# Kernel tuning notes

Measured on AMD Instinct MI355X. Metric: run time of the kernel, lower is better.

Reference implementation:

```python
"""Hybrid bidirectional encoder trunk: DEPTH layers, each one adaLN-modulated parallel mixer sub-layer.

Each layer: adaLN (shift/scale/gate from conditioning c) around a pre-RMSNorm. A single combined
input projection feeds three parallel token mixers at width 1024 each:
  A) bidirectional RG-LRU (Griffin) after a width-4 near-centred depthwise conv,
  B) bidirectional grouped-query attention with QK-RMSNorm and 2-D axial rotary positions,
     swept in 128-query blocks,
  C) short gated convolution y = B * conv3(C * x) (LFM2 style).
Every branch is multiplied by its own SiLU gate path (Mamba-style widening, no separate channel
mixer), projected to D_MODEL, merged by per-channel sigmoid gates computed from the normalised
input (one gate per branch), then passed through one output projection and added to the residual
stream through the adaLN gate.

Inputs:  x (BATCH, SEQ, D_MODEL) f32, c (BATCH, D_MODEL) f32, per-layer parameters stacked on a
leading DEPTH axis.  Output: (BATCH, SEQ, D_MODEL).
"""
import jax, jax.numpy as jnp
from jax import lax
import numpy as np

D_MODEL = 1024
BATCH = 2
SEQ = 16384
DEPTH = 2

GRID_W = 64
MIX_W = D_MODEL
EPS = 1e-6
D_RNN = MIX_W
RNN_BLOCKS = 4
RNN_BW = D_RNN // RNN_BLOCKS
CONV_A_W = 4
CONV_A_LEFT = 2
LRU_C = 8.0
N_HEADS = 8
N_KV = 2
HEAD_DIM = MIX_W // N_HEADS
GROUP = N_HEADS // N_KV
ROPE_THETA = 10000.0
Q_BLOCK = 128
D_CONV = MIX_W
CONV_C_W = 3
CONV_C_LEFT = 1
N_BRANCH = 3
IN_SIZES = (D_RNN, D_RNN,
            N_HEADS * HEAD_DIM, N_KV * HEAD_DIM, N_KV * HEAD_DIM, N_HEADS * HEAD_DIM,
            D_CONV, D_CONV, D_CONV, D_CONV,
            N_BRANCH * D_MODEL)
N_IN = sum(IN_SIZES)


def rms_norm(x, g):
    xf = x.astype(jnp.float32)
    y = xf * lax.rsqrt(jnp.mean(xf * xf, axis=-1, keepdims=True) + EPS)
    return (y * g.astype(jnp.float32)).astype(x.dtype)


def dwconv(x, w, left):
    K = w.shape[0]
    S = x.shape[1]
    xp = jnp.pad(x, ((0, 0), (left, K - 1 - left), (0, 0)))
    y = xp[:, 0:S] * w[0]
    for k in range(1, K):
        y = y + xp[:, k:k + S] * w[k]
    return y


def _combine(e1, e2):
    a1, b1 = e1
    a2, b2 = e2
    return a1 * a2, a2 * b1 + b2


def rg_lru_dir(x, w_r, b_r, w_i, b_i, lam, reverse):
    B_, S, _ = x.shape
    xb = x.reshape(B_, S, RNN_BLOCKS, RNN_BW)
    r = jax.nn.sigmoid(jnp.einsum('bsnc,ncd->bsnd', xb, w_r).reshape(B_, S, D_RNN) + b_r)
    i = jax.nn.sigmoid(jnp.einsum('bsnc,ncd->bsnd', xb, w_i).reshape(B_, S, D_RNN) + b_i)
    log_a = -LRU_C * r.astype(jnp.float32) * jax.nn.softplus(-lam.astype(jnp.float32))
    a = jnp.exp(log_a)
    u = jnp.sqrt(-jnp.expm1(2.0 * log_a)) * (i * x).astype(jnp.float32)
    _, h = lax.associative_scan(_combine, (a, u), axis=1, reverse=reverse)
    return h


def axial_rope_tables(S):
    rows = S // GRID_W
    row = jnp.repeat(jnp.arange(rows, dtype=jnp.float32), GRID_W)
    col = jnp.tile(jnp.arange(GRID_W, dtype=jnp.float32), rows)
    half = HEAD_DIM // 2
    inv = ROPE_THETA ** (-jnp.arange(0, half, 2, dtype=jnp.float32) / half)
    ang_r = row[:, None] * inv
    ang_c = col[:, None] * inv
    return jnp.cos(ang_r), jnp.sin(ang_r), jnp.cos(ang_c), jnp.sin(ang_c)


def rope_1d(x, cos, sin):
    f = x.shape[-1] // 2
    x1, x2 = x[..., :f], x[..., f:]
    cs = cos[None, :, None, :]
    sn = sin[None, :, None, :]
    return jnp.concatenate([x1 * cs - x2 * sn, x2 * cs + x1 * sn], axis=-1)


def apply_axial_rope(x, tabs):
    cos_r, sin_r, cos_c, sin_c = tabs
    half = HEAD_DIM // 2
    xf = x.astype(jnp.float32)
    y = jnp.concatenate([rope_1d(xf[..., :half], cos_r, sin_r),
                         rope_1d(xf[..., half:], cos_c, sin_c)], axis=-1)
    return y.astype(x.dtype)


def gqa_attention(q, k, v, q_g, k_g, tabs):
    B_, S, _ = q.shape
    q = q.reshape(B_, S, N_HEADS, HEAD_DIM)
    k = k.reshape(B_, S, N_KV, HEAD_DIM)
    v = v.reshape(B_, S, N_KV, HEAD_DIM)
    q = apply_axial_rope(rms_norm(q, q_g), tabs) * (HEAD_DIM ** -0.5)
    k = apply_axial_rope(rms_norm(k, k_g), tabs)
    qb = q.reshape(B_, S // Q_BLOCK, Q_BLOCK, N_KV, GROUP, HEAD_DIM).transpose(1, 0, 2, 3, 4, 5)

    def block(qi):
        s = jnp.einsum('bqkgd,bskd->bkgqs', qi, k).astype(jnp.float32)
        p = jax.nn.softmax(s, axis=-1).astype(v.dtype)
        return jnp.einsum('bkgqs,bskd->bqkgd', p, v)

    o = lax.map(block, qb)
    return o.transpose(1, 0, 2, 3, 4, 5).reshape(B_, S, N_HEADS * HEAD_DIM)


def setup_inputs(seed: int = 0) -> dict:
    key = jax.random.key(seed)
    ks = jax.random.split(key, 20)
    f32 = jnp.float32
    nrm = lambda k, shp, s: jax.random.normal(k, shp, f32) * s
    a8 = jax.random.uniform(ks[12], (DEPTH, 2, D_RNN), f32, minval=0.9, maxval=0.999)
    a = a8 ** (1.0 / LRU_C)
    lam = jnp.log(a) - jnp.log1p(-a)
    return {
        "x": nrm(ks[0], (BATCH, SEQ, D_MODEL), 1.0),
        "c": nrm(ks[1], (BATCH, D_MODEL), 1.0),
        "w_ada": nrm(ks[2], (DEPTH, D_MODEL, 3 * D_MODEL), 0.5 * D_MODEL ** -0.5),
        "b_ada": nrm(ks[3], (DEPTH, 3 * D_MODEL), 0.01),
        "norm_g": 1.0 + nrm(ks[4], (DEPTH, D_MODEL), 0.02),
        "w_in": nrm(ks[5], (DEPTH, D_MODEL, N_IN), D_MODEL ** -0.5),
        "conv_a_w": nrm(ks[6], (DEPTH, CONV_A_W, D_RNN), CONV_A_W ** -0.5),
        "conv_a_b": nrm(ks[7], (DEPTH, D_RNN), 0.01),
        "w_rg": nrm(ks[8], (DEPTH, 2, RNN_BLOCKS, RNN_BW, RNN_BW), RNN_BW ** -0.5),
        "b_rg": nrm(ks[9], (DEPTH, 2, D_RNN), 0.01),
        "w_ig": nrm(ks[10], (DEPTH, 2, RNN_BLOCKS, RNN_BW, RNN_BW), RNN_BW ** -0.5),
        "b_ig": nrm(ks[11], (DEPTH, 2, D_RNN), 0.01),
        "lru_lam": lam,
        "q_norm_g": 1.0 + nrm(ks[13], (DEPTH, HEAD_DIM), 0.02),
        "k_norm_g": 1.0 + nrm(ks[14], (DEPTH, HEAD_DIM), 0.02),
        "conv_c_w": nrm(ks[15], (DEPTH, CONV_C_W, D_CONV), CONV_C_W ** -0.5),
        "w_branch": nrm(ks[16], (DEPTH, N_BRANCH, MIX_W, D_MODEL), MIX_W ** -0.5),
        "w_out": nrm(ks[17], (DEPTH, D_MODEL, D_MODEL), D_MODEL ** -0.5),
    }


def reference(x, c, w_ada, b_ada, norm_g, w_in, conv_a_w, conv_a_b, w_rg, b_rg, w_ig, b_ig,
              lru_lam, q_norm_g, k_norm_g, conv_c_w, w_branch, w_out):
    B_, S, D = x.shape
    tabs = axial_rope_tables(S)
    offsets = [int(o) for o in np.cumsum(IN_SIZES)[:-1]]
    for l in range(DEPTH):
        mod = c @ w_ada[l] + b_ada[l]
        shift, scale, gate = jnp.split(mod, 3, axis=-1)
        h = rms_norm(x, norm_g[l]) * (1.0 + scale[:, None, :]) + shift[:, None, :]
        proj = h @ w_in[l]
        (xa, ga, q, k, v, gb, xc, bc, cc, gc, mg) = jnp.split(proj, offsets, axis=-1)

        ua = dwconv(xa, conv_a_w[l], CONV_A_LEFT) + conv_a_b[l]
        hf = rg_lru_dir(ua, w_rg[l, 0], b_rg[l, 0], w_ig[l, 0], b_ig[l, 0], lru_lam[l, 0], False)
        hb = rg_lru_dir(ua, w_rg[l, 1], b_rg[l, 1], w_ig[l, 1], b_ig[l, 1], lru_lam[l, 1], True)
        ya = (hf + hb).astype(x.dtype) * jax.nn.silu(ga)

        yb = gqa_attention(q, k, v, q_norm_g[l], k_norm_g[l], tabs) * jax.nn.silu(gb)

        yc = bc * dwconv(cc * xc, conv_c_w[l], CONV_C_LEFT) * jax.nn.silu(gc)

        br = jnp.stack([ya, yb, yc], axis=2)
        pb = jnp.einsum('bskw,kwd->bskd', br, w_branch[l])
        gates = jax.nn.sigmoid(mg).reshape(B_, S, N_BRANCH, D)
        merged = jnp.einsum('bskd,bskd->bsd', gates, pb)
        x = x + gate[:, None, :] * (merged @ w_out[l])
    return x
```

## Files before the change

### kernel.hip

```cpp
#include <hip/hip_runtime.h>
#include <hip/hip_cooperative_groups.h>
#include <hip/hip_bf16.h>
#include <cstdio>
#include <cstdint>
namespace cg = cooperative_groups;

#define LAS __attribute__((address_space(3)))
typedef unsigned short bf16_t;
typedef short bf16x8 __attribute__((ext_vector_type(8)));
typedef float f32x4 __attribute__((ext_vector_type(4)));
typedef float f32x2 __attribute__((ext_vector_type(2)));
typedef unsigned u32x4 __attribute__((ext_vector_type(4)));
typedef unsigned u32x2 __attribute__((ext_vector_type(2)));

constexpr int DM = 1024, SEQ = 16384, NBATCH = 2, DEPTH = 2, NIN = 11776;
constexpr int NPH_PER = 9, NPHASES = 1 + DEPTH * NBATCH * NPH_PER;
constexpr float EPS = 1e-6f;
constexpr float LOG2E = 1.4426950408889634f;

constexpr size_t MiB = 1u << 20;
constexpr size_t WS_MOD = 0;
constexpr size_t WS_ROPE = 64 * 1024;
constexpr size_t WS_SA = 1 * MiB, WS_SH = 2 * MiB, WS_CARRY = 3 * MiB;
constexpr size_t WS_WIN = 4 * MiB, WS_WG = 50 * MiB, WS_WBR = 54 * MiB, WS_WOUT = 66 * MiB;
constexpr size_t WS_H = 70 * MiB;
constexpr size_t WS_XA = 102 * MiB;
constexpr size_t WS_SGA = 134 * MiB;
constexpr size_t WS_Q = 166 * MiB;
constexpr size_t WS_K = 198 * MiB, WS_V = 206 * MiB;
constexpr size_t WS_SGB = 214 * MiB;
constexpr size_t WS_XC = 246 * MiB, WS_BC = 278 * MiB, WS_CC = 310 * MiB, WS_SGC = 342 * MiB;
constexpr size_t WS_LA = WS_XC, WS_U = WS_BC;
constexpr size_t WS_SMG = 374 * MiB;
constexpr size_t WS_YC = 470 * MiB;
constexpr size_t WS_END = 502 * MiB;
constexpr int LDS_BYTES = 131072 + 1024;

__device__ __forceinline__ float bf2f(bf16_t v) { return __uint_as_float((unsigned)v << 16); }
__device__ __forceinline__ unsigned f2bf(float f) { unsigned u = __float_as_uint(f); return (u + 0x7fffu + ((u >> 16) & 1u)) >> 16; }
__device__ __forceinline__ unsigned cvt_pk_bf16(float lo, float hi) { unsigned r; asm("v_cvt_pk_bf16_f32 %0, %1, %2" : "=v"(r) : "v"(lo), "v"(hi)); return r; }
__device__ __forceinline__ void unpack8(const u32x4 w, float (&f)[8]) {
#pragma unroll
    for (int i = 0; i < 4; ++i) { f[2 * i] = __uint_as_float(w[i] << 16); f[2 * i + 1] = __uint_as_float(w[i] & 0xffff0000u); }
}
__device__ __forceinline__ u32x4 pack8(const float (&f)[8]) {
    u32x4 w; w.x = cvt_pk_bf16(f[0], f[1]); w.y = cvt_pk_bf16(f[2], f[3]); w.z = cvt_pk_bf16(f[4], f[5]); w.w = cvt_pk_bf16(f[6], f[7]); return w;
}
__device__ __forceinline__ float sigmoidf_(float v) { return __builtin_amdgcn_rcpf(1.f + __expf(-v)); }
__device__ __forceinline__ float wave_sum(float v) {
#pragma unroll
    for (int o = 1; o < 64; o <<= 1) v += __shfl_xor(v, o);
    return v;
}
#define LDS_WAIT() asm volatile("s_waitcnt lgkmcnt(0)" ::: "memory")
#define VM_WAIT() asm volatile("s_waitcnt vmcnt(0)" ::: "memory")

namespace pg8 {
constexpr int BM = 256, BK = 64, HALF = 128, HTB = HALF * BK * 2, STAGE_BYTES = 8 * HTB, NXCD = 8, WGM = 8;
__device__ __forceinline__ int lds_byte(int r, int c) { const int st = (r >> 4) * 2 + (c >> 5), rr = r & 15, cc = c & 31, ob = rr * 64 + cc * 2; return st * 1024 + (ob ^ (((ob >> 9) & 1) << 5)); }
__device__ __forceinline__ void stage_rc(int b, int& R, int& C) { const int st = b / 1024, sb = b % 1024, swz = sb ^ (((sb >> 9) & 1) << 5); R = (st >> 1) * 16 + swz / 64; C = (st & 1) * 32 + (swz % 64) / 2; }
__device__ __forceinline__ int perm32(int rho) { const int n = rho >> 4, i = rho & 15; return 8 * (i >> 2) + 4 * n + (i & 3); }

struct Unit { int pm, pn, kk; };
struct Gemm { const bf16_t* A; const bf16_t* Bt; int lda, ldb, K; long a1, a2; };

struct StaticOrder {
    int nM, nN, nwg, G, c;
    __device__ void init(int M, int N, int G_, int c_) { nM = M / BM; nN = N / BM; nwg = nM * nN; G = G_; c = c_; }
    __device__ bool next(int i, Unit& u) const {
        const long L = (long)i * G + c; if (L >= nwg) return false;
        int wgid = (int)L; { const int q = nwg / NXCD, r = nwg % NXCD, xcd = wgid % NXCD, off = wgid / NXCD; wgid = (xcd < r ? xcd * (q + 1) : r * (q + 1) + (xcd - r) * q) + off; }
        const int nig = WGM * nN, gid = wgid / nig, fm = gid * WGM, gsz = (nM - fm) < WGM ? (nM - fm) : WGM;
        u.pm = fm + ((wgid % nig) % gsz); u.pn = (wgid % nig) / gsz; u.kk = 0; return true;
    }
};
struct BranchOrder {
    StaticOrder so;
    __device__ bool next(int i, Unit& u) const { const int ti = i / 3, kk = i - 3 * ti; if (!so.next(ti, u)) return false; u.kk = kk; return true; }
};

template <int MODE> __device__ __forceinline__ const char* unitA(const Gemm& g, const Unit& u) {
    const char* p = (const char*)g.A + (size_t)u.pm * BM * g.lda * 2;
    if (MODE == 1) p += (((u.pn >> 1) & 3) * 256) * 2;
    if (MODE == 2) p += (u.kk == 1 ? g.a1 : (u.kk == 2 ? g.a2 : 0l));
    return p;
}
template <int MODE> __device__ __forceinline__ const char* unitB(const Gemm& g, const Unit& u) {
    const char* p = (const char*)g.Bt + (size_t)u.pn * BM * g.ldb * 2;
    if (MODE == 2) p += (size_t)u.kk * 1024 * 1024 * 2;
    return p;
}

template <class Epi, class Sched, int MODE>
__device__ __forceinline__ void gemm_phase(LAS unsigned char* lds, const Gemm g, const Sched& S, const Epi& E, const int tid) {
    const int wid = __builtin_amdgcn_readfirstlane(tid >> 6), lane = tid & 63, wr = wid >> 2, wc = wid & 3, fr = lane & 15, fq = lane >> 4;
    const int K = g.K, nt = K / BK;
    unsigned voffA[2], voffB[2];
#pragma unroll
    for (int i = 0; i < 2; ++i) { int R, C; stage_rc(tid * 16 + i * 8192, R, C); const int Rb = (R & ~31) + perm32(R & 31);
        voffA[i] = (unsigned)(R * g.lda + C) * 2u; voffB[i] = (unsigned)(Rb * g.ldb + C) * 2u; }
    const size_t kstep = (size_t)(BK * 2);
    const size_t hstepA = (size_t)HALF * g.lda * 2, hstepB = (size_t)HALF * g.ldb * 2;
    const unsigned ldsw = (unsigned)wid * 1024u;
    const int aoff = lds_byte(wr * 64 + fr, fq * 8), boff = lds_byte(wc * 32 + fr, fq * 8);
#define PG8_SA(b, h) (((b) * 2 + (h)) * HTB)
#define PG8_SB(b, h) ((4 + (b) * 2 + (h)) * HTB)
// ... 250 lines not shown
  od = __builtin_amdgcn_mfma_f32_32x32x16_bf16(pa2, PK(l2, h2), od, 0, 0, 0);
  od = __builtin_amdgcn_mfma_f32_32x32x16_bf16(pa3, PK(l3, h3), od, 0, 0, 0);
#undef PK
}
__device__ __forceinline__ void pv_d0(f32x16* o, int vb, bf16x8 pa0, bf16x8 pa1, bf16x8 pa2, bf16x8 pa3) {
  pv_one<0>(o[0], vb, pa0, pa1, pa2, pa3); pv_one<1>(o[1], vb, pa0, pa1, pa2, pa3); pv_one<2>(o[2], vb, pa0, pa1, pa2, pa3); pv_one<3>(o[3], vb, pa0, pa1, pa2, pa3);
}
__device__ __forceinline__ void attn_dense_body(const bf16* Qb, const bf16* __restrict__ Kh, const bf16* __restrict__ Vh,
                                                bf16_t* Ob, const bf16_t* __restrict__ Gb, int seq, char* lds, const int tid) {
  const int wid = tid >> 6, lane = tid & 63, r32 = lane & 31, hi = lane >> 5;
  bf16* V_lds = (bf16*)lds; bf16* K_lds = (bf16*)(lds + 2 * SHM_V);
  float* ws = (float*)(lds + 2 * SHM_V + 2 * SHM_K) + wid * 64; float* li_l = ws; float* al_l = ws + 32;
  float m_reg = -1e30f, l_reg = 0; f32x16 o[4] = {}; bf16x8 qr[8];
  const bf16* Qw = Qb + (long)(wid * QBLK + r32) * LDQ + hi * 8;
#pragma unroll
  for (int d0 = 0; d0 < 8; ++d0) qr[d0] = *reinterpret_cast<const bf16x8*>(Qw + d0 * 16);
  const int sr = tid >> 4, sc = (tid & 15) * 8, vst0 = v_st(sr, sc), vst1 = v_st(32 + sr, sc);
  const int vb0 = (int)(uintptr_t)V_lds + v_rd_base(lane);
  struct { bf16x8 vs0, vs1, ks0, ks1; } sr_[2];
#define SLOAD(i, k0) do { sr_[i].vs0 = *reinterpret_cast<const bf16x8*>(&Vh[(long)((k0) + sr) * LDK + sc]); sr_[i].vs1 = *reinterpret_cast<const bf16x8*>(&Vh[(long)((k0) + 32 + sr) * LDK + sc]); \
    sr_[i].ks0 = *reinterpret_cast<const bf16x8*>(&Kh[(long)((k0) + sr) * LDK + sc]); sr_[i].ks1 = *reinterpret_cast<const bf16x8*>(&Kh[(long)((k0) + 32 + sr) * LDK + sc]); } while (0)
#define SWRITE(b, i) do { *(bf16x8*)((char*)V_lds + (b) * SHM_V + vst0) = sr_[i].vs0;          \
    *(bf16x8*)((char*)V_lds + (b) * SHM_V + vst1) = sr_[i].vs1; int kc = sc * 2;               \
    *(bf16x8*)((char*)K_lds + (b) * SHM_K + KSWZ(sr, kc)) = sr_[i].ks0;                       \
    *(bf16x8*)((char*)K_lds + (b) * SHM_K + KSWZ(32 + sr, kc)) = sr_[i].ks1; } while (0)
#define SWAIT() asm volatile("s_waitcnt vmcnt(4)" ::: "memory")
#define RESC(a) do { if (__any((a) < 1.f)) { if (hi == 0) al_l[r32] = (a); asm volatile("s_waitcnt lgkmcnt(0)" ::: "memory"); \
    for (int d = 0; d < 4; ++d) for (int r = 0; r < 16; ++r) o[d][r] *= al_l[crow(r, hi)]; } } while (0)
  f32x16 pA0, pA1, pB0, pB1; float mnA, mnB, alA, alB; bf16x8 pa0, pa1, pa2, pa3; const int NT = seq / KVBLK;
  constexpr int SE = 0, SO = 1;
  SLOAD(SE, 0); asm volatile("s_waitcnt vmcnt(0)" ::: "memory"); SWRITE(0, SE); __syncthreads();
  qkt(pA0, pA1, K_lds, qr, r32, hi); partialSM(pA0, pA1, m_reg, mnA, alA);
  SLOAD(SO, KVBLK); if (2 < NT) SLOAD(SE, 2 * KVBLK);
  SWAIT(); SWRITE(1, SO); __syncthreads();
#pragma nounroll
  for (int j = 1; j + 1 < NT; j += 2) {
    SBAR(); qkt(pB0, pB1, (bf16*)((char*)K_lds + SHM_K), qr, r32, hi);
    finishSM(pA0, pA1, alA, l_reg, pa0, pa1, pa2, pa3); SBAR();
    SLOAD(SO, (j + 2) * KVBLK); SBAR();
    pv_d0(o, vb0, pa0, pa1, pa2, pa3); partialSM(pB0, pB1, m_reg, mnB, alB);
    __syncthreads(); SWAIT(); SWRITE(0, SE);
    RESC(alB); __syncthreads();
    SBAR(); qkt(pA0, pA1, K_lds, qr, r32, hi);
    finishSM(pB0, pB1, alB, l_reg, pa0, pa1, pa2, pa3); SBAR();
    if (j + 3 < NT) SLOAD(SE, (j + 3) * KVBLK); SBAR();
    pv_d0(o, vb0 + (int)SHM_V, pa0, pa1, pa2, pa3); partialSM(pA0, pA1, m_reg, mnA, alA);
    __syncthreads(); SWAIT(); SWRITE(1, SO);
    RESC(alA); __syncthreads();
  }
  SBAR(); qkt(pB0, pB1, (bf16*)((char*)K_lds + SHM_K), qr, r32, hi);
  finishSM(pA0, pA1, alA, l_reg, pa0, pa1, pa2, pa3); SBAR();
  pv_d0(o, vb0, pa0, pa1, pa2, pa3); partialSM(pB0, pB1, m_reg, mnB, alB);
  __syncthreads(); RESC(alB);
  finishSM(pB0, pB1, alB, l_reg, pa0, pa1, pa2, pa3); SBAR();
  pv_d0(o, vb0 + (int)SHM_V, pa0, pa1, pa2, pa3);
  if (hi == 0) li_l[r32] = l_reg; asm volatile("s_waitcnt lgkmcnt(0)" ::: "memory");
  float rli[16];
#pragma unroll
  for (int r = 0; r < 16; ++r) rli[r] = __builtin_amdgcn_rcpf(li_l[crow(r, hi)]);
  __syncthreads();
  { bf16_t* stg = (bf16_t*)lds + wid * 4096;
#pragma unroll
    for (int r = 0; r < 16; ++r) { const int orow = crow(r, hi);
#pragma unroll
      for (int d0 = 0; d0 < 4; ++d0) stg[orow * 128 + d0 * 32 + r32] = (bf16_t)f2bf(o[d0][r] * rli[r]); }
    asm volatile("s_waitcnt lgkmcnt(0)" ::: "memory");
    bf16_t* Ow = Ob + (long)(wid * QBLK) * LDO; const bf16_t* Gw = Gb + (long)(wid * QBLK) * LDO;
#pragma unroll 2
    for (int i = 0; i < 8; ++i) { const int row = i * 4 + (lane >> 4), ch = lane & 15;
      float ov[8], gv[8]; unpack8(*(const u32x4*)(stg + row * 128 + ch * 8), ov); unpack8(*(const u32x4*)(Gw + (long)row * LDO + ch * 8), gv);
#pragma unroll
      for (int j = 0; j < 8; ++j) ov[j] *= gv[j];
      *(u32x4*)(Ow + (long)row * LDO + ch * 8) = pack8(ov); } }
  __syncthreads();
#undef SLOAD
#undef SWRITE
#undef SWAIT
#undef RESC
}
#undef KSWZ
#undef SBAR
}

#ifndef PHM
#define PHM 1023
#endif
struct Args { const float* in[18]; float* out; unsigned char* ws; int ph_lo, ph_hi; };
typedef const __attribute__((address_space(4))) Args* KArgs;
enum { I_X = 0, I_C, I_WADA, I_BADA, I_NORMG, I_WIN, I_CAW, I_CAB, I_WRG, I_BRG, I_WIG, I_BIG, I_LAM, I_QG, I_KG, I_CCW, I_WBR, I_WOUT };

__device__ __forceinline__ void transpose_item(const float* W, int ldw, bf16_t* dst, int ldd, LAS float* scr, int lane) {
#pragma unroll 8
    for (int i = 0; i < 32; ++i) { const int kk = 2 * i + (lane >> 5); scr[kk * 33 + (lane & 31)] = W[(size_t)kk * ldw + (lane & 31)]; }
    LDS_WAIT();
    const int c = lane & 7;
#pragma unroll
    for (int j = 0; j < 4; ++j) { const int n = (lane >> 3) + 8 * j; const LAS float* s = scr + (8 * c) * 33 + n;
        u32x4 o; o.x = cvt_pk_bf16(s[0 * 33], s[1 * 33]); o.y = cvt_pk_bf16(s[2 * 33], s[3 * 33]); o.z = cvt_pk_bf16(s[4 * 33], s[5 * 33]); o.w = cvt_pk_bf16(s[6 * 33], s[7 * 33]);
        *(u32x4*)(dst + (size_t)n * ldd + 8 * c) = o; }
    LDS_WAIT();
}

__device__ __forceinline__ void phase_prologue(KArgs a, unsigned char* wsb, LAS unsigned char* lds, int tid, int lane, int wave, int bid, int G) {
    unsigned char* ws = wsb;
    {
        LAS float* red = (LAS float*)lds;
        for (int it = bid; it < 96; it += G) {
            const int l = it / 48, jb = it % 48, j = jb * 64 + lane;
            const float* wa = a->in[I_WADA] + (size_t)l * 1024 * 3072 + j; const float* c0 = a->in[I_C]; const float* c1 = c0 + 1024;
            float a0 = 0.f, a1 = 0.f; const int kb = wave * 128;
#pragma unroll 16
            for (int k = 0; k < 128; ++k) { const float w = wa[(size_t)(kb + k) * 3072]; a0 += c0[kb + k] * w; a1 += c1[kb + k] * w; }
            red[(wave * 2 + 0) * 64 + lane] = a0; red[(wave * 2 + 1) * 64 + lane] = a1;
            __syncthreads();
            if (tid < 128) { const int bb = tid >> 6; float s = 0.f;
#pragma unroll
                for (int w = 0; w < 8; ++w) s += red[(w * 2 + bb) * 64 + lane];
                ((float*)(ws + WS_MOD))[(l * 2 + bb) * 3072 + j] = s + a->in[I_BADA][l * 3072 + j]; }
            __syncthreads();
        }
    }
    {
        float* rc = (float*)(ws + WS_ROPE); float* rs = rc + 320 * 32;
        for (int e = bid * 512 + tid; e < 320 * 32; e += G * 512) {
            const int pos = e >> 5, i = e & 31; const int p = pos < 256 ? pos : pos - 256;
            const float inv = __builtin_amdgcn_exp2f(-((float)(2 * i)) * (13.287712379549449f / 64.0f));
            const float ang = (float)p * inv;
            rc[e] = __cosf(ang); rs[e] = __sinf(ang);
        }
    }
    {
        LAS float* scr = (LAS float*)(lds + 8192 + wave * 12288);
        const int gw = bid * 8 + wave, NGW = G * 8;
        constexpr int I_IN = 2 * 16 * 368, I_G = 1024, I_BR = 3072, I_OUT = 1024, NITEMS = I_IN + I_G + I_BR + I_OUT;
        for (int it = gw; it < NITEMS; it += NGW) {
            int r = it;
            if (r < I_IN) { const int l = r / 5888, q = r % 5888, kb = q / 368, nb = q % 368;
                transpose_item(a->in[I_WIN] + (size_t)l * 1024 * NIN + (size_t)(64 * kb) * NIN + 32 * nb, NIN,
                               (bf16_t*)(ws + WS_WIN) + (size_t)l * NIN * 1024 + (size_t)(32 * nb) * 1024 + 64 * kb, 1024, scr, lane); continue; }
            r -= I_IN;
            if (r < I_G) { const int mi = r >> 5, sub = r & 31, kb = sub >> 3, nblk = sub & 7;
                const int nb = mi & 3, gate = (mi >> 2) & 1, dir = (mi >> 3) & 1, l = mi >> 4;
                const float* src = (gate ? a->in[I_WIG] : a->in[I_WRG]) + (size_t)((l * 2 + dir) * 4 + nb) * 65536 + (size_t)(64 * kb) * 256 + 32 * nblk;
                const int n0 = 32 * nblk, hh = n0 >> 7, pn = (dir * 4 + nb) * 2 + hh, row = pn * 256 + gate * 128 + (n0 & 127);
                transpose_item(src, 256, (bf16_t*)(ws + WS_WG) + (size_t)l * 4096 * 256 + (size_t)row * 256 + 64 * kb, 256, scr, lane); continue; }
            r -= I_G;
            if (r < I_BR) { const int mi = r >> 9, sub = r & 511, kb = sub >> 5, nblk = sub & 31;
                transpose_item(a->in[I_WBR] + (size_t)mi * 1048576 + (size_t)(64 * kb) * 1024 + 32 * nblk, 1024,
                               (bf16_t*)(ws + WS_WBR) + (size_t)mi * 1048576 + (size_t)(32 * nblk) * 1024 + 64 * kb, 1024, scr, lane); continue; }
            r -= I_BR;
            { const int mi = r >> 9, sub = r & 511, kb = sub >> 5, nblk = sub & 31;
                transpose_item(a->in[I_WOUT] + (size_t)mi * 1048576 + (size_t)(64 * kb) * 1024 + 32 * nblk, 1024,
                               (bf16_t*)(ws + WS_WOUT) + (size_t)mi * 1048576 + (size_t)(32 * nblk) * 1024 + 64 * kb, 1024, scr, lane); }
        }
    }
}

__device__ __forceinline__ void phase_h(KArgs a, unsigned char* wsb, int l, int b, int lane, int wave, int bid, int G) {
    const float* xin = (l == 0 ? a->in[I_X] : a->out) + (size_t)b * SEQ * DM;
    const float* mod = (const float*)(wsb + WS_MOD) + (l * 2 + b) * 3072;
    bf16_t* H = (bf16_t*)(wsb + WS_H);
    f32x4 gs[4], sh[4];
#pragma unroll
    for (int j = 0; j < 4; ++j) { const int col = 4 * lane + 256 * j;
        const f32x4 g = *(const f32x4*)(a->in[I_NORMG] + l * 1024 + col), sc = *(const f32x4*)(mod + 1024 + col);
        gs[j] = g * (sc + 1.0f); sh[j] = *(const f32x4*)(mod + col); }
    const int gw = bid * 8 + wave, NGW = G * 8;
    for (int m = gw; m < SEQ; m += NGW) {
        const f32x4* xr = (const f32x4*)(xin + (size_t)m * DM) + lane;
        f32x4 v[4]; float s = 0.f;
#pragma unroll
        for (int j = 0; j < 4; ++j) { v[j] = xr[64 * j]; s += (v[j].x * v[j].x + v[j].y * v[j].y) + (v[j].z * v[j].z + v[j].w * v[j].w); }
        const float rstd = __builtin_amdgcn_rsqf(wave_sum(s) * (1.f / DM) + EPS);
        u32x2* o8 = (u32x2*)(H + (size_t)m * DM) + lane;
#pragma unroll
        for (int j = 0; j < 4; ++j) { const f32x4 o = v[j] * rstd * gs[j] + sh[j]; u32x2 w; w.x = cvt_pk_bf16(o.x, o.y); w.y = cvt_pk_bf16(o.z, o.w); o8[64 * j] = w; }
    }
}

__device__ __forceinline__ void ldrow8(const bf16_t* base, int t, int ch, float (&v)[8]) {
    if (t < 0 || t >= SEQ) {
#pragma unroll
        for (int j = 0; j < 8; ++j) v[j] = 0.f;
    } else unpack8(*(const u32x4*)(base + (size_t)t * 1024 + ch), v);
}
__device__ __forceinline__ void ld8f32(const float* p, float (&v)[8]) {
    const f32x4 a = *(const f32x4*)p, b = *(const f32x4*)(p + 4);
    v[0] = a.x; v[1] = a.y; v[2] = a.z; v[3] = a.w; v[4] = b.x; v[5] = b.y; v[6] = b.z; v[7] = b.w;
}

__device__ __forceinline__ void phase_elem(KArgs a, unsigned char* wsb, int l, int lane, int wave, int bid, int G) {
    unsigned char* ws = wsb;
    const int gw = bid * 8 + wave, NGW = G * 8;
    for (int it = gw; it < 2048; it += NGW) {
        const int run = it >> 1, hf = it & 1, ch = hf * 512 + lane * 8, t0 = run * 16;
        {
            const bf16_t* XA = (const bf16_t*)(ws + WS_XA); bf16_t* UA = (bf16_t*)(ws + WS_H);
            float w0[8], w1[8], w2[8], w3[8], bb[8];
            const float* cw = a->in[I_CAW] + (size_t)l * 4 * 1024 + ch;
            ld8f32(cw, w0); ld8f32(cw + 1024, w1); ld8f32(cw + 2048, w2); ld8f32(cw + 3072, w3); ld8f32(a->in[I_CAB] + l * 1024 + ch, bb);
            float xm2[8], xm1[8], x0[8], xp1[8];
            ldrow8(XA, t0 - 2, ch, xm2); ldrow8(XA, t0 - 1, ch, xm1); ldrow8(XA, t0, ch, x0);
#pragma unroll
            for (int s = 0; s < 16; ++s) { const int t = t0 + s;
                ldrow8(XA, t + 1, ch, xp1);
                float o[8];
#pragma unroll
                for (int j = 0; j < 8; ++j) o[j] = w0[j] * xm2[j] + w1[j] * xm1[j] + w2[j] * x0[j] + w3[j] * xp1[j] + bb[j];
                *(u32x4*)(UA + (size_t)t * 1024 + ch) = pack8(o);
#pragma unroll
                for (int j = 0; j < 8; ++j) { xm2[j] = xm1[j]; xm1[j] = x0[j]; x0[j] = xp1[j]; } }
        }
        {
            const bf16_t* XC = (const bf16_t*)(ws + WS_XC); const bf16_t* CC = (const bf16_t*)(ws + WS_CC);
            const bf16_t* BC = (const bf16_t*)(ws + WS_BC); const bf16_t* SGC = (const bf16_t*)(ws + WS_SGC); bf16_t* YC = (bf16_t*)(ws + WS_YC);
            float w0[8], w1[8], w2[8];
            const float* cw = a->in[I_CCW] + (size_t)l * 3 * 1024 + ch;
            ld8f32(cw, w0); ld8f32(cw + 1024, w1); ld8f32(cw + 2048, w2);
            float pm1[8], p0[8], pp1[8], t1[8], t2[8];
            ldrow8(XC, t0 - 1, ch, t1); ldrow8(CC, t0 - 1, ch, t2);
#pragma unroll
            for (int j = 0; j < 8; ++j) pm1[j] = t1[j] * t2[j];
            ldrow8(XC, t0, ch, t1); ldrow8(CC, t0, ch, t2);
#pragma unroll
            for (int j = 0; j < 8; ++j) p0[j] = t1[j] * t2[j];
#pragma unroll
            for (int s = 0; s < 16; ++s) { const int t = t0 + s;
                ldrow8(XC, t + 1, ch, t1); ldrow8(CC, t + 1, ch, t2);
#pragma unroll
                for (int j = 0; j < 8; ++j) pp1[j] = t1[j] * t2[j];
                ldrow8(BC, t, ch, t1); ldrow8(SGC, t, ch, t2);
                float o[8];
#pragma unroll
                for (int j = 0; j < 8; ++j) o[j] = t1[j] * (w0[j] * pm1[j] + w1[j] * p0[j] + w2[j] * pp1[j]) * t2[j];
                *(u32x4*)(YC + (size_t)t * 1024 + ch) = pack8(o);
#pragma unroll
                for (int j = 0; j < 8; ++j) { pm1[j] = p0[j]; p0[j] = pp1[j]; } }
        }
        {
            bf16_t* Q = (bf16_t*)(ws + WS_Q); bf16_t* Kb = (bf16_t*)(ws + WS_K);
            const float* rc = (const float*)(ws + WS_ROPE); const float* rs = rc + 320 * 32;
            const int d0 = (lane & 15) * 8, i0 = (lane & 3) * 8;
            float qg[8], kg[8];
            ld8f32(a->in[I_QG] + l * 128 + d0, qg); ld8f32(a->in[I_KG] + l * 128 + d0, kg);
            const bool second = (lane & 4) != 0;
            for (int i = 0; i < 8; ++i) {
                const int tok = run * 16 + hf * 8 + i; const int prow = tok >> 6, pcol = tok & 63;
                const int tp = (d0 < 64) ? prow : 256 + pcol;
                float cs[8], sn[8]; ld8f32(rc + tp * 32 + i0, cs); ld8f32(rs + tp * 32 + i0, sn);
#pragma unroll
                for (int part = 0; part < 3; ++part) {
                    bf16_t* p = (part < 2) ? (Q + (size_t)tok * 1024 + part * 512 + lane * 8) : (Kb + (size_t)tok * 256 + (lane & 31) * 8);
                    float v[8]; unpack8(*(const u32x4*)p, v);
                    float ss = 0.f;
#pragma unroll
                    for (int j = 0; j < 8; ++j) ss += v[j] * v[j];
                    ss += __shfl_xor(ss, 1); ss += __shfl_xor(ss, 2); ss += __shfl_xor(ss, 4); ss += __shfl_xor(ss, 8);
                    const float rstd = __builtin_amdgcn_rsqf(ss * (1.f / 128.f) + EPS);
                    float o[8];
#pragma unroll
                    for (int j = 0; j < 8; ++j) { const float y = v[j] * rstd * (part < 2 ? qg[j] : kg[j]); const float pr = __shfl_xor(y, 4);
                        o[j] = y * cs[j] + (second ? pr : -pr) * sn[j]; }
                    if (part < 2 || lane < 32) *(u32x4*)p = pack8(o);
                }
            }
        }
    }
}

__device__ __forceinline__ void phase_scan_a(KArgs a, unsigned char* wsb, int lane, int wave, int bid, int G) {
    unsigned char* ws = wsb;
    const int gw = bid * 8 + wave, NGW = G * 8;
    for (int it = gw; it < 2048; it += NGW) {
        const int c = it >> 4, dir = (it >> 3) & 1, ch = (it & 7) * 128 + lane * 2;
        const bf16_t* LA = (const bf16_t*)(ws + WS_LA + (size_t)dir * 64 * MiB) + ch;
        const bf16_t* UU = (const bf16_t*)(ws + WS_U + (size_t)dir * 64 * MiB) + ch;
        float s0 = 0.f, s1 = 0.f, h0 = 0.f, h1 = 0.f;
#pragma unroll 16
        for (int st = 0; st < 128; ++st) { const int t = dir == 0 ? c * 128 + st : c * 128 + 127 - st;
            const unsigned wl = *(const unsigned*)(LA + (size_t)t * 1024), wu = *(const unsigned*)(UU + (size_t)t * 1024);
            const float l0 = __uint_as_float(wl << 16), l1 = __uint_as_float(wl & 0xffff0000u);
            const float u0 = __uint_as_float(wu << 16), u1 = __uint_as_float(wu & 0xffff0000u);
            h0 = __builtin_amdgcn_exp2f(l0) * h0 + u0; h1 = __builtin_amdgcn_exp2f(l1) * h1 + u1; s0 += l0; s1 += l1; }
        *(f32x2*)((float*)(ws + WS_SA) + (c * 2 + dir) * 1024 + ch) = (f32x2){s0, s1};
        *(f32x2*)((float*)(ws + WS_SH) + (c * 2 + dir) * 1024 + ch) = (f32x2){h0, h1};
    }
}
__device__ __forceinline__ void phase_scan_b(KArgs a, unsigned char* wsb, int lane, int wave, int bid, int G) {
    unsigned char* ws = wsb;
    if (wave != 0) return;
    const float* SA = (const float*)(ws + WS_SA); const float* SH = (const float*)(ws + WS_SH); float* CR = (float*)(ws + WS_CARRY);
    for (int it = bid; it < 32; it += G) {
        const int dir = it >> 4, ch = (it & 15) * 64 + lane;
        float carry = 0.f;
#pragma unroll 16
        for (int s = 0; s < 128; ++s) { const int c = dir == 0 ? s : 127 - s; const int idx = (c * 2 + dir) * 1024 + ch;
            CR[idx] = carry; carry = __builtin_amdgcn_exp2f(SA[idx]) * carry + SH[idx]; }
    }
}
__device__ __forceinline__ void phase_scan_c(KArgs a, unsigned char* wsb, int lane, int wave, int bid, int G) {
    unsigned char* ws = wsb;
    const int gw = bid * 8 + wave, NGW = G * 8;
    const float* CR = (const float*)(ws + WS_CARRY);
    for (int it = gw; it < 2048; it += NGW) {
        const int c = it >> 4, ch = (it & 15) * 64 + lane;
        bf16_t* YA = (bf16_t*)(ws + WS_XA) + ch; const bf16_t* SGA = (const bf16_t*)(ws + WS_SGA) + ch;
        { const bf16_t* LA = (const bf16_t*)(ws + WS_LA) + ch; const bf16_t* UU = (const bf16_t*)(ws + WS_U) + ch;
            float h = CR[(c * 2 + 0) * 1024 + ch];
#pragma unroll 16
            for (int st = 0; st < 128; ++st) { const size_t o = (size_t)(c * 128 + st) * 1024;
                h = __builtin_amdgcn_exp2f(bf2f(LA[o])) * h + bf2f(UU[o]); YA[o] = (bf16_t)f2bf(h); } }
        VM_WAIT();
        { const bf16_t* LA = (const bf16_t*)(ws + WS_LA + 64 * MiB) + ch; const bf16_t* UU = (const bf16_t*)(ws + WS_U + 64 * MiB) + ch;
            float h = CR[(c * 2 + 1) * 1024 + ch];
#pragma unroll 16
            for (int st = 0; st < 128; ++st) { const size_t o = (size_t)(c * 128 + 127 - st) * 1024;
                h = __builtin_amdgcn_exp2f(bf2f(LA[o])) * h + bf2f(UU[o]);
                const float y = (bf2f(YA[o]) + h) * bf2f(SGA[o]); YA[o] = (bf16_t)f2bf(y); } }
    }
}

__global__ void __launch_bounds__(512, 2) mk_fwd(Args args) {
    extern __shared__ __attribute__((aligned(16))) unsigned char lds[];
    cg::grid_group grid = cg::this_grid();
    LAS unsigned char* L = (LAS unsigned char*)lds;
    for (int ph = args.ph_lo; ph < args.ph_hi; ++ph) {
        int tid = threadIdx.x; asm volatile("" : "+v"(tid));
        int G = gridDim.x, bid = blockIdx.x; asm volatile("" : "+s"(G), "+s"(bid));
        KArgs ap = (KArgs)__builtin_amdgcn_kernarg_segment_ptr(); asm volatile("" : "+s"(ap));
        unsigned char* ws = ap->ws; asm volatile("" : "+s"(ws));
        const int lane = tid & 63, wave = __builtin_amdgcn_readfirstlane(tid >> 6);
        if (ph == 0) { if (PHM & 512) phase_prologue(ap, ws, L, tid, lane, wave, bid, G); }
        else {
            const int q = ph - 1, lb = q / NPH_PER, k = q - lb * NPH_PER, l = lb >> 1, b = lb & 1;
            if (k == 0) { if (PHM & 1) phase_h(ap, ws, l, b, lane, wave, bid, G); }
            else if (k == 1) { if (PHM & 2) {
                pg8::Gemm g{(const bf16_t*)(ws + WS_H), (const bf16_t*)(ws + WS_WIN) + (size_t)l * NIN * 1024, 1024, 1024, 1024, 0, 0};
                pg8::StaticOrder S; S.init(SEQ, NIN, G, bid);
                pg8::EpiInProj E{ws};
                pg8::gemm_phase<pg8::EpiInProj, pg8::StaticOrder, 0>(L, g, S, E, tid); }
            } else if (k == 2) { if (PHM & 4) phase_elem(ap, ws, l, lane, wave, bid, G); }
            else if (k == 3) {
                if (PHM & 8) {
                    pg8::Gemm g{(const bf16_t*)(ws + WS_H), (const bf16_t*)(ws + WS_WG) + (size_t)l * 4096 * 256, 1024, 256, 256, 0, 0};
                    pg8::StaticOrder S; S.init(SEQ, 4096, G, bid);
                    pg8::EpiGates E{ws, ap->in[I_BRG] + l * 2048, ap->in[I_BIG] + l * 2048, ap->in[I_LAM] + l * 2048};
                    pg8::gemm_phase<pg8::EpiGates, pg8::StaticOrder, 1>(L, g, S, E, tid);
                }
                if (PHM & 256) {
                    const int v = (G % 8 == 0) ? (bid % 8) * (G / 8) + bid / 8 : bid;
                    const int per = (512 + G - 1) / G;
                    for (int i = 0; i < per; ++i) { const int idx = v * per + i; if (idx >= 512) break;
                        const int h = idx >> 6, qb = idx & 63, kvh = h >> 2;
                        const attn::bf16* Qb = (const attn::bf16*)(ws + WS_Q) + (size_t)qb * 256 * 1024 + h * 128;
                        const attn::bf16* Kh = (const attn::bf16*)(ws + WS_K) + kvh * 128;
                        const attn::bf16* Vh = (const attn::bf16*)(ws + WS_V) + kvh * 128;
                        bf16_t* Ob = (bf16_t*)(ws + WS_Q) + (size_t)qb * 256 * 1024 + h * 128;
                        const bf16_t* Gb = (const bf16_t*)(ws + WS_SGB) + (size_t)qb * 256 * 1024 + h * 128;
                        attn::attn_dense_body(Qb, Kh, Vh, Ob, Gb, SEQ, (char*)lds, tid);
                    }
                }
            } else if (k == 4) { if (PHM & 16) phase_scan_a(ap, ws, lane, wave, bid, G); }
            else if (k == 5) { if (PHM & 16) phase_scan_b(ap, ws, lane, wave, bid, G); }
            else if (k == 6) { if (PHM & 32) phase_scan_c(ap, ws, lane, wave, bid, G); }
            else if (k == 7) { if (PHM & 64) {
                pg8::Gemm g{(const bf16_t*)(ws + WS_XA), (const bf16_t*)(ws + WS_WBR) + (size_t)l * 3 * 1048576, 1024, 1024, 1024,
                            (long)WS_Q - (long)WS_XA, (long)WS_YC - (long)WS_XA};
                pg8::BranchOrder S; S.so.init(SEQ, 1024, G, bid);
                pg8::EpiBranch E{ws};
                pg8::gemm_phase<pg8::EpiBranch, pg8::BranchOrder, 2>(L, g, S, E, tid); }
            } else if (PHM & 128) {
                pg8::Gemm g{(const bf16_t*)(ws + WS_SGA), (const bf16_t*)(ws + WS_WOUT) + (size_t)l * 1048576, 1024, 1024, 1024, 0, 0};
                pg8::StaticOrder S; S.init(SEQ, 1024, G, bid);
                const float* xi = (l == 0 ? ap->in[I_X] : ap->out) + (size_t)b * SEQ * DM;
                pg8::EpiOut E{xi, ap->out + (size_t)b * SEQ * DM, (const float*)(ws + WS_MOD) + (l * 2 + b) * 3072 + 2048};
                pg8::gemm_phase<pg8::EpiOut, pg8::StaticOrder, 0>(L, g, S, E, tid);
            }
        }
        if (ph + 1 < args.ph_hi) grid.sync();
    }
}

extern "C" void kernel_launch(void* const* d_in, const int* in_sizes, int n_in, void* d_out, int out_size, void* d_ws, size_t ws_size, hipStream_t stream) {
    static int grid = 0;
    if (grid == 0) {
        if (n_in != 18 || ws_size < WS_END) { fprintf(stderr, "kernel_launch: need 18 inputs and >= %zu bytes of workspace (got %d, %zu)\n", (size_t)WS_END, n_in, ws_size); grid = -1; return; }
        int dev = 0, cus = 0, per_cu = 0;
        hipGetDevice(&dev);
        hipDeviceGetAttribute(&cus, hipDeviceAttributeMultiprocessorCount, dev);
        if (hipFuncSetAttribute((const void*)mk_fwd, hipFuncAttributeMaxDynamicSharedMemorySize, LDS_BYTES) != hipSuccess) { fprintf(stderr, "kernel_launch: hipFuncSetAttribute failed\n"); grid = -1; return; }
        if (hipOccupancyMaxActiveBlocksPerMultiprocessor(&per_cu, (const void*)mk_fwd, 512, LDS_BYTES) != hipSuccess || per_cu < 1) { fprintf(stderr, "kernel_launch: occupancy query gave %d\n", per_cu); per_cu = 1; }
        (void)hipGetLastError();
        grid = cus * 1;
    }
    if (grid < 0) return;
    Args a{};
    for (int i = 0; i < 18; ++i) a.in[i] = (const float*)d_in[i];
    a.out = (float*)d_out; a.ws = (unsigned char*)d_ws; a.ph_lo = 0; a.ph_hi = NPHASES;
    void* kargs[] = {&a};
    hipError_t e = hipLaunchCooperativeKernel((const void*)mk_fwd, dim3(grid), dim3(512), kargs, LDS_BYTES, stream);
    if (e != hipSuccess) fprintf(stderr, "kernel_launch: cooperative launch failed: %s (grid %d)\n", hipGetErrorString(e), grid);
}
```

Measured before the change: 9.067 ms.

## Replace grid.sync with hierarchical per-XCD barrier and fold carry scan into scan phase

Replaces the cooperative grid.sync between phases with a custom two-level barrier: blocks first synchronise per XCD via atomic counters, then one representative per XCD meets at a top-level counter. The separate carry-propagation phase for the bidirectional RG-LRU is removed; each chunk worker now recomputes its forward and backward carries from the chunk summaries and buffers the forward scan in LDS, so the backward pass can fuse the add and gate. This removes one grid-wide phase per layer-batch and aims to cut barrier latency. The costs are redundant carry recomputation, a host memset per launch, spin-with-timeout logic, and __restrict__ hints that add aliasing risk.

```diff
diff --git a/kernel.hip b/kernel.hip
--- a/kernel.hip
+++ b/kernel.hip
@@ -14,14 +14,15 @@
 typedef unsigned u32x2 __attribute__((ext_vector_type(2)));
 
 constexpr int DM = 1024, SEQ = 16384, NBATCH = 2, DEPTH = 2, NIN = 11776;
-constexpr int NPH_PER = 9, NPHASES = 1 + DEPTH * NBATCH * NPH_PER;
+constexpr int NPH_PER = 8, NPHASES = 1 + DEPTH * NBATCH * NPH_PER;
 constexpr float EPS = 1e-6f;
 constexpr float LOG2E = 1.4426950408889634f;
 
 constexpr size_t MiB = 1u << 20;
 constexpr size_t WS_MOD = 0;
 constexpr size_t WS_ROPE = 64 * 1024;
-constexpr size_t WS_SA = 1 * MiB, WS_SH = 2 * MiB, WS_CARRY = 3 * MiB;
+constexpr size_t WS_BAR = 256 * 1024;
+constexpr size_t WS_SA = 1 * MiB, WS_SH = 2 * MiB;
 constexpr size_t WS_WIN = 4 * MiB, WS_WG = 50 * MiB, WS_WBR = 54 * MiB, WS_WOUT = 66 * MiB;
 constexpr size_t WS_H = 70 * MiB;
 constexpr size_t WS_XA = 102 * MiB;
@@ -438,6 +439,68 @@
 #undef SBAR
 }
 
+
+#define XB_TMO      128
+#define XB_XCNT(j)  (256  + 64 * (j))
+#define XB_XSUB(j)  (1280 + 64 * (j))
+#define XB_XGEN(j)  (2304 + 64 * (j))
+#define XB_TOP      3328
+#define XB_TOPGEN   3392
+#define XCD_BAR_WORDS 3456
+#define XB_SPIN_CAP (1u << 22)
+__device__ __forceinline__ unsigned xb_ld(unsigned* p)              { return __hip_atomic_load(p, __ATOMIC_RELAXED, __HIP_MEMORY_SCOPE_AGENT); }
+__device__ __forceinline__ unsigned xb_add(unsigned* p, unsigned v) { return __hip_atomic_fetch_add(p, v, __ATOMIC_RELAXED, __HIP_MEMORY_SCOPE_AGENT); }
+__device__ __forceinline__ unsigned xb_xcc_id() { return (unsigned)__builtin_amdgcn_s_getreg((3 << 11) | 20) & 0xFu; }
+#define XB_SPIN(cond, bar) do { unsigned _sp = 0; while (cond) { __builtin_amdgcn_s_sleep(1); \
+    if ((++_sp & 255u) == 0u) { if (xb_ld(&(bar)[XB_TMO])) break; if (_sp > XB_SPIN_CAP) { atomicAdd(&(bar)[XB_TMO], 1u); break; } } } } while (0)
+struct XcdBarrier { unsigned* bar; unsigned x; volatile LAS unsigned* st; };
+__device__ __forceinline__ XcdBarrier xcd_barrier_post(unsigned* bar, volatile LAS unsigned* st) {
+    XcdBarrier b; b.bar = bar; b.x = xb_xcc_id(); b.st = st;
+    if (threadIdx.x == 0) (void)xb_add(&bar[XB_XCNT(b.x)], 1u);
+    return b;
+}
+__device__ __forceinline__ void xcd_barrier_complete(unsigned* bar, unsigned x, unsigned& nloc, unsigned& nx) {
+    const unsigned G = gridDim.x * gridDim.y * gridDim.z;
+    unsigned sum, cnt, mine, sp = 0u;
+    for (;;) {
+        sum = 0u; cnt = 0u; mine = 0u;
+#pragma unroll
+        for (unsigned j = 0; j < 16; ++j) { const unsigned c = xb_ld(&bar[XB_XCNT(j)]); sum += c; cnt += (c > 0u) ? 1u : 0u; mine = (j == x) ? c : mine; }
+        if (sum == G) break;
+        __builtin_amdgcn_s_sleep(1);
+        if ((++sp & 255u) == 0u) { if (xb_ld(&bar[XB_TMO])) break; if (sp > XB_SPIN_CAP) { atomicAdd(&bar[XB_TMO], 1u); break; } }
+    }
+    nloc = mine > 0u ? mine : 1u; nx = cnt > 0u ? cnt : 1u;
+}
+__device__ __forceinline__ void xcd_barrier(const XcdBarrier& b) {
+    asm volatile("s_waitcnt vmcnt(0)" ::: "memory");
+    __syncthreads();
+    if (threadIdx.x == 0) {
+        unsigned* bar = b.bar;
+        __builtin_amdgcn_s_waitcnt(0);
+        unsigned nloc = b.st[0], nx = b.st[1];
+        if (nloc == 0u) { xcd_barrier_complete(bar, b.x, nloc, nx); b.st[0] = nloc; b.st[1] = nx; }
+        const unsigned old = xb_add(&bar[XB_XSUB(b.x)], 1u);
+        const unsigned gen = old / nloc;
+        if (old + 1u == (gen + 1u) * nloc) {
+            __builtin_amdgcn_fence(__ATOMIC_RELEASE, "agent");
+            asm volatile("s_waitcnt vmcnt(0)" ::: "memory");
+            const unsigned og = xb_add(&bar[XB_TOP], 1u);
+            const unsigned tg = og / nx;
+            if (og + 1u == (tg + 1u) * nx) xb_add(&bar[XB_TOPGEN], 1u);
+            else XB_SPIN(xb_ld(&bar[XB_TOPGEN]) == tg, bar);
+            __builtin_amdgcn_fence(__ATOMIC_ACQUIRE, "agent");
+            xb_add(&bar[XB_XGEN(b.x)], 1u);
+            asm volatile("s_waitcnt vmcnt(0)" ::: "memory");
+        } else {
+            XB_SPIN(xb_ld(&bar[XB_XGEN(b.x)]) == gen, bar);
+            __builtin_amdgcn_fence(__ATOMIC_ACQUIRE, "agent");
+            asm volatile("s_waitcnt vmcnt(0)" ::: "memory");
+        }
+    }
+    __syncthreads();
+}
+
 #ifndef PHM
 #define PHM 1023
 #endif
@@ -534,7 +597,7 @@
     }
 }
 
-__device__ __forceinline__ void ldrow8(const bf16_t* base, int t, int ch, float (&v)[8]) {
+__device__ __forceinline__ void ldrow8(const bf16_t* __restrict__ base, int t, int ch, float (&v)[8]) {
     if (t < 0 || t >= SEQ) {
 #pragma unroll
         for (int j = 0; j < 8; ++j) v[j] = 0.f;
@@ -551,7 +614,7 @@
     for (int it = gw; it < 2048; it += NGW) {
         const int run = it >> 1, hf = it & 1, ch = hf * 512 + lane * 8, t0 = run * 16;
         {
-            const bf16_t* XA = (const bf16_t*)(ws + WS_XA); bf16_t* UA = (bf16_t*)(ws + WS_H);
+            const bf16_t* __restrict__ XA = (const bf16_t*)(ws + WS_XA); bf16_t* __restrict__ UA = (bf16_t*)(ws + WS_H);
             float w0[8], w1[8], w2[8], w3[8], bb[8];
             const float* cw = a->in[I_CAW] + (size_t)l * 4 * 1024 + ch;
             ld8f32(cw, w0); ld8f32(cw + 1024, w1); ld8f32(cw + 2048, w2); ld8f32(cw + 3072, w3); ld8f32(a->in[I_CAB] + l * 1024 + ch, bb);
@@ -568,8 +631,8 @@
                 for (int j = 0; j < 8; ++j) { xm2[j] = xm1[j]; xm1[j] = x0[j]; x0[j] = xp1[j]; } }
         }
         {
-            const bf16_t* XC = (const bf16_t*)(ws + WS_XC); const bf16_t* CC = (const bf16_t*)(ws + WS_CC);
-            const bf16_t* BC = (const bf16_t*)(ws + WS_BC); const bf16_t* SGC = (const bf16_t*)(ws + WS_SGC); bf16_t* YC = (bf16_t*)(ws + WS_YC);
+            const bf16_t* __restrict__ XC = (const bf16_t*)(ws + WS_XC); const bf16_t* __restrict__ CC = (const bf16_t*)(ws + WS_CC);
+            const bf16_t* __restrict__ BC = (const bf16_t*)(ws + WS_BC); const bf16_t* __restrict__ SGC = (const bf16_t*)(ws + WS_SGC); bf16_t* __restrict__ YC = (bf16_t*)(ws + WS_YC);
             float w0[8], w1[8], w2[8];
             const float* cw = a->in[I_CCW] + (size_t)l * 3 * 1024 + ch;
             ld8f32(cw, w0); ld8f32(cw + 1024, w1); ld8f32(cw + 2048, w2);
@@ -642,37 +705,43 @@
         *(f32x2*)((float*)(ws + WS_SH) + (c * 2 + dir) * 1024 + ch) = (f32x2){h0, h1};
     }
 }
-__device__ __forceinline__ void phase_scan_b(KArgs a, unsigned char* wsb, int lane, int wave, int bid, int G) {
-    unsigned char* ws = wsb;
-    if (wave != 0) return;
-    const float* SA = (const float*)(ws + WS_SA); const float* SH = (const float*)(ws + WS_SH); float* CR = (float*)(ws + WS_CARRY);
-    for (int it = bid; it < 32; it += G) {
-        const int dir = it >> 4, ch = (it & 15) * 64 + lane;
-        float carry = 0.f;
-#pragma unroll 16
-        for (int s = 0; s < 128; ++s) { const int c = dir == 0 ? s : 127 - s; const int idx = (c * 2 + dir) * 1024 + ch;
-            CR[idx] = carry; carry = __builtin_amdgcn_exp2f(SA[idx]) * carry + SH[idx]; }
-    }
-}
-__device__ __forceinline__ void phase_scan_c(KArgs a, unsigned char* wsb, int lane, int wave, int bid, int G) {
+__device__ __forceinline__ void phase_scan_c(unsigned char* wsb, LAS unsigned char* lds, int lane, int wave, int bid, int G) {
     unsigned char* ws = wsb;
     const int gw = bid * 8 + wave, NGW = G * 8;
-    const float* CR = (const float*)(ws + WS_CARRY);
+    const float* __restrict__ SA = (const float*)(ws + WS_SA); const float* __restrict__ SH = (const float*)(ws + WS_SH);
     for (int it = gw; it < 2048; it += NGW) {
         const int c = it >> 4, ch = (it & 15) * 64 + lane;
-        bf16_t* YA = (bf16_t*)(ws + WS_XA) + ch; const bf16_t* SGA = (const bf16_t*)(ws + WS_SGA) + ch;
-        { const bf16_t* LA = (const bf16_t*)(ws + WS_LA) + ch; const bf16_t* UU = (const bf16_t*)(ws + WS_U) + ch;
-            float h = CR[(c * 2 + 0) * 1024 + ch];
-#pragma unroll 16
-            for (int st = 0; st < 128; ++st) { const size_t o = (size_t)(c * 128 + st) * 1024;
-                h = __builtin_amdgcn_exp2f(bf2f(LA[o])) * h + bf2f(UU[o]); YA[o] = (bf16_t)f2bf(h); } }
-        VM_WAIT();
-        { const bf16_t* LA = (const bf16_t*)(ws + WS_LA + 64 * MiB) + ch; const bf16_t* UU = (const bf16_t*)(ws + WS_U + 64 * MiB) + ch;
-            float h = CR[(c * 2 + 1) * 1024 + ch];
-#pragma unroll 16
-            for (int st = 0; st < 128; ++st) { const size_t o = (size_t)(c * 128 + 127 - st) * 1024;
-                h = __builtin_amdgcn_exp2f(bf2f(LA[o])) * h + bf2f(UU[o]);
-                const float y = (bf2f(YA[o]) + h) * bf2f(SGA[o]); YA[o] = (bf16_t)f2bf(y); } }
+        float cf = 0.f, cb = 0.f;
+#pragma unroll 8
+        for (int sidx = 0; sidx < c; ++sidx) { const int idx = (sidx * 2) * 1024 + ch; cf = __builtin_amdgcn_exp2f(SA[idx]) * cf + SH[idx]; }
+#pragma unroll 8
+        for (int sidx = 127; sidx > c; --sidx) { const int idx = (sidx * 2 + 1) * 1024 + ch; cb = __builtin_amdgcn_exp2f(SA[idx]) * cb + SH[idx]; }
+        const bf16_t* __restrict__ LAf = (const bf16_t*)(ws + WS_LA) + ch; const bf16_t* __restrict__ UUf = (const bf16_t*)(ws + WS_U) + ch;
+        const bf16_t* __restrict__ LAb = (const bf16_t*)(ws + WS_LA + 64 * MiB) + ch; const bf16_t* __restrict__ UUb = (const bf16_t*)(ws + WS_U + 64 * MiB) + ch;
+        const bf16_t* __restrict__ SGA = (const bf16_t*)(ws + WS_SGA) + ch; bf16_t* __restrict__ YA = (bf16_t*)(ws + WS_XA) + ch;
+        LAS bf16_t* hfs = (LAS bf16_t*)(lds + wave * 16384) + lane;
+        float h = cf;
+        { const bf16_t* pl = LAf + (size_t)c * 128 * 1024; const bf16_t* pu = UUf + (size_t)c * 128 * 1024;
+#pragma unroll 1
+            for (int blk = 0; blk < 8; ++blk) {
+                float l[16], u[16];
+#pragma unroll
+                for (int i = 0; i < 16; ++i) { l[i] = bf2f(pl[i * 1024]); u[i] = bf2f(pu[i * 1024]); }
+#pragma unroll
+                for (int i = 0; i < 16; ++i) { h = __builtin_amdgcn_exp2f(l[i]) * h + u[i]; hfs[(blk * 16 + i) * 64] = (bf16_t)f2bf(h); }
+                pl += 16 * 1024; pu += 16 * 1024; } }
+        h = cb;
+        { const size_t e0 = (size_t)(c * 128 + 112) * 1024;
+            const bf16_t* pl = LAb + e0; const bf16_t* pu = UUb + e0; const bf16_t* pg = SGA + e0; bf16_t* py = YA + e0;
+#pragma unroll 1
+            for (int blk = 7; blk >= 0; --blk) {
+                float l[16], u[16], g[16];
+#pragma unroll
+                for (int i = 0; i < 16; ++i) { l[i] = bf2f(pl[i * 1024]); u[i] = bf2f(pu[i * 1024]); g[i] = bf2f(pg[i * 1024]); }
+#pragma unroll
+                for (int i = 15; i >= 0; --i) { h = __builtin_amdgcn_exp2f(l[i]) * h + u[i];
+                    py[i * 1024] = (bf16_t)f2bf((bf2f(hfs[(blk * 16 + i) * 64]) + h) * g[i]); }
+                pl -= 16 * 1024; pu -= 16 * 1024; pg -= 16 * 1024; py -= 16 * 1024; } }
     }
 }
 
@@ -680,6 +749,9 @@
     extern __shared__ __attribute__((aligned(16))) unsigned char lds[];
     cg::grid_group grid = cg::this_grid();
     LAS unsigned char* L = (LAS unsigned char*)lds;
+    if (threadIdx.x < 2) ((LAS unsigned*)(L + 131072))[threadIdx.x] = 0u;
+    __syncthreads();
+    (void)xcd_barrier_post((unsigned*)(args.ws + WS_BAR), (volatile LAS unsigned*)(L + 131072));
     for (int ph = args.ph_lo; ph < args.ph_hi; ++ph) {
         int tid = threadIdx.x; asm volatile("" : "+v"(tid));
         int G = gridDim.x, bid = blockIdx.x; asm volatile("" : "+s"(G), "+s"(bid));
@@ -717,9 +789,8 @@
                     }
                 }
             } else if (k == 4) { if (PHM & 16) phase_scan_a(ap, ws, lane, wave, bid, G); }
-            else if (k == 5) { if (PHM & 16) phase_scan_b(ap, ws, lane, wave, bid, G); }
-            else if (k == 6) { if (PHM & 32) phase_scan_c(ap, ws, lane, wave, bid, G); }
-            else if (k == 7) { if (PHM & 64) {
+            else if (k == 5) { if (PHM & 32) phase_scan_c(ws, L, lane, wave, bid, G); }
+            else if (k == 6) { if (PHM & 64) {
                 pg8::Gemm g{(const bf16_t*)(ws + WS_XA), (const bf16_t*)(ws + WS_WBR) + (size_t)l * 3 * 1048576, 1024, 1024, 1024,
                             (long)WS_Q - (long)WS_XA, (long)WS_YC - (long)WS_XA};
                 pg8::BranchOrder S; S.so.init(SEQ, 1024, G, bid);
@@ -733,7 +804,7 @@
                 pg8::gemm_phase<pg8::EpiOut, pg8::StaticOrder, 0>(L, g, S, E, tid);
             }
         }
-        if (ph + 1 < args.ph_hi) grid.sync();
+        if (ph + 1 < args.ph_hi) { if (ph == args.ph_lo) grid.sync(); else { XcdBarrier xbar; xbar.bar = (unsigned*)(ws + WS_BAR); xbar.x = xb_xcc_id(); xbar.st = (volatile LAS unsigned*)(L + 131072); xcd_barrier(xbar); } }
     }
 }
 
@@ -750,6 +821,7 @@
         grid = cus * 1;
     }
     if (grid < 0) return;
+    if (hipMemsetAsync((char*)d_ws + WS_BAR, 0, 16384, stream) != hipSuccess) { fprintf(stderr, "kernel_launch: memset failed\n"); return; }
     Args a{};
     for (int i = 0; i < 18; ++i) a.in[i] = (const float*)d_in[i];
     a.out = (float*)d_out; a.ws = (unsigned char*)d_ws; a.ph_lo = 0; a.ph_hi = NPHASES;
```

New measurement: 8.507 ms. -6.2%, faster.
